# Kernel optimization log

Hardware: AMD Instinct MI355X
Metric: run time of the kernel (lower is better)

## Reference

```python
"""Hybrid bidirectional diffusion / flow-matching backbone over latent tokens with a context prefix.

Inputs:
  x      (BATCH, SEQ, D_MODEL)      noisy latent tokens, flattened grid, row = t // GRID_W, col = t % GRID_W
  c      (BATCH, D_MODEL)           per-sample conditioning (timestep + pooled condition)
  ctx    (BATCH, CTX_LEN, D_MODEL)  context tokens (un-noised prefix, no positions)
  c_ctx  (D_MODEL,)                 learned modulation vector for context tokens
  plus per-layer parameters (stacked per mixer type).
Layer i uses mixer (i mod 3): 0 = Fourier token mixing, 1 = bidirectional mLSTM, 2 = grouped-query
attention with 2-D axial rotary positions. Each layer: RMSNorm -> adaLN shift/scale -> mixer branch
(gated by SiLU path) -> out projection -> adaLN-gated residual add. Output: final RMSNorm of the
latent stream, shape (BATCH, SEQ, D_MODEL).
"""
import functools
import jax, jax.numpy as jnp
from jax import lax

D_MODEL = 2048
BATCH = 16
SEQ = 2048
DEPTH = 4

GRID_W = 64
CTX_LEN = 256
N_MIXERS = 3
EPS = 1e-6

F_GROUPS = 4
M_HEADS = 8
M_DQK = D_MODEL // (2 * M_HEADS)
M_DV = D_MODEL // M_HEADS
M_QK = M_HEADS * M_DQK
M_V = M_HEADS * M_DV
M_CHUNK = 64
M_IN = 2 * M_QK + 3 * M_V + 4 * M_HEADS
A_HEADS = 16
A_KV = 4
A_HD = 128
A_GROUP = A_HEADS // A_KV
A_Q = A_HEADS * A_HD
A_KVW = A_KV * A_HD
A_IN = 2 * A_Q + 2 * A_KVW
A_BLOCK = 128
A_ROT_AXIS = A_HD // 2
ROPE_THETA = 10000.0

N_FNET = (DEPTH + 2) // 3
N_MLSTM = (DEPTH + 1) // 3
N_ATTN = DEPTH // 3


def _rmsnorm(x, g):
    x32 = x.astype(jnp.float32)
    y = x32 * lax.rsqrt(jnp.mean(x32 * x32, axis=-1, keepdims=True) + EPS)
    return (y * g.astype(jnp.float32)).astype(x.dtype)


def _fourier_mix(h):
    B, T, D = h.shape
    hg = h.astype(jnp.float32).reshape(B, T, F_GROUPS, D // F_GROUPS)
    y = jnp.fft.fft2(hg, axes=(1, 3), norm='ortho').real
    return y.reshape(B, T, D).astype(h.dtype)


def _fnet_branch(h, w_gate, w_out):
    return (_fourier_mix(h) * jax.nn.silu(h @ w_gate)) @ w_out


def _mlstm_chunk(carry, xs, emit):
    C, n, m = carry
    q, k, v, ig, lf = xs
    L = lf.shape[-1]
    b = jnp.cumsum(lf, axis=-1)
    b_end = b[..., -1]
    g = b_end[..., None] - b + ig
    m_new = jnp.maximum(b_end + m, jnp.max(g, axis=-1))
    w = jnp.exp(g - m_new[..., None])
    decay = jnp.exp(b_end + m - m_new)
    C_new = decay[..., None, None] * C + jnp.einsum('bhsd,bhse->bhde', k * w[..., None], v)
    n_new = decay[..., None] * n + jnp.einsum('bhs,bhsd->bhd', w, k)
    if not emit:
        return (C_new, n_new, m_new), None
    order = jnp.tril(jnp.ones((L, L), dtype=bool))
    dmat = jnp.where(order, b[..., :, None] - b[..., None, :] + ig[..., None, :], -jnp.inf)
    inter = b + m[..., None]
    m_t = jnp.maximum(inter, jnp.max(dmat, axis=-1))
    s = jnp.einsum('bhtd,bhsd->bhts', q, k) * jnp.exp(dmat - m_t[..., None])
    a = jnp.exp(inter - m_t)
    num = a[..., None] * jnp.einsum('bhtd,bhde->bhte', q, C) + jnp.einsum('bhts,bhse->bhte', s, v)
    den = a * jnp.einsum('bhtd,bhd->bht', q, n) + jnp.sum(s, axis=-1)
    h = num / jnp.maximum(jnp.abs(den), jnp.exp(-m_t))[..., None]
    return (C_new, n_new, m_new), h


def _mlstm_scan(q, k, v, ig, lf, state, emit):
    B, NH, T, _ = q.shape
    nc = T // M_CHUNK

    def to_chunks(a):
        a = a.reshape(a.shape[:2] + (nc, M_CHUNK) + a.shape[3:])
        return jnp.moveaxis(a, 2, 0)

    xs = (to_chunks(q), to_chunks(k), to_chunks(v), to_chunks(ig), to_chunks(lf))
    state, h = lax.scan(functools.partial(_mlstm_chunk, emit=emit), state, xs)
    if emit:
        h = jnp.moveaxis(h, 0, 2).reshape(B, NH, T, M_DV)
    return state, h


def _mlstm_bidir(q, k, v, ig_f, lf_f, ig_b, lf_b, st_f, st_b, emit):
    st_f, h_f = _mlstm_scan(q, k, v, ig_f, lf_f, st_f, emit)
    flip = lambda a: jnp.flip(a, axis=2)
    st_b, h_b = _mlstm_scan(flip(q), flip(k), flip(v), flip(ig_b), flip(lf_b), st_b, emit)
    h = (h_f + flip(h_b)) if emit else None
    return st_f, st_b, h


def _mlstm_branch(h_lat, h_ctx, w_in, b_gate, hn, w_out, ctx_out):
    f32 = jnp.float32
    idx = [M_QK, 2 * M_QK, 2 * M_QK + M_V, 2 * M_QK + 2 * M_V, 2 * M_QK + 2 * M_V + 4 * M_HEADS]

    def project(h):
        B, T, _ = h.shape
        q, k, v, o, g, z = jnp.split(h @ w_in, idx, axis=-1)
        heads = lambda a, d: a.reshape(B, T, M_HEADS, d).transpose(0, 2, 1, 3).astype(f32)
        q = heads(q, M_DQK) * (M_DQK ** -0.5)
        k = heads(k, M_DQK)
        v = heads(v, M_DV)
        g = (g.astype(f32) + b_gate.astype(f32)).reshape(B, T, 4, M_HEADS).transpose(2, 0, 3, 1)
        ig_f, fg_f, ig_b, fg_b = g[0], g[1], g[2], g[3]
        scan_in = (q, k, v, ig_f, jax.nn.log_sigmoid(fg_f), ig_b, jax.nn.log_sigmoid(fg_b))
        return scan_in, o, z

    def finish(h, o, z):
        B, _, T, _ = h.shape
        h = h.transpose(0, 2, 1, 3)
        y = jax.nn.sigmoid(o.astype(f32)).reshape(B, T, M_HEADS, M_DV) * h
        y = _rmsnorm(y, hn.reshape(M_HEADS, M_DV)).reshape(B, T, M_V).astype(z.dtype)
        return (y * jax.nn.silu(z)) @ w_out

    B = h_ctx.shape[0]
    zero = (jnp.zeros((B, M_HEADS, M_DQK, M_DV), f32), jnp.zeros((B, M_HEADS, M_DQK), f32),
            jnp.zeros((B, M_HEADS), f32))
    ctx_in, o_c, z_c = project(h_ctx)
    st_f, st_b, h_c = _mlstm_bidir(*ctx_in, zero, zero, emit=ctx_out)
    lat_in, o_x, z_x = project(h_lat)
    _, _, h_x = _mlstm_bidir(*lat_in, st_f, st_b, emit=True)
    y_lat = finish(h_x, o_x, z_x)
    y_ctx = finish(h_c, o_c, z_c) if ctx_out else None
    return y_lat, y_ctx


def _rope_tables(T):
    rows = T // GRID_W
    r = jnp.repeat(jnp.arange(rows), GRID_W).astype(jnp.float32)
    col = jnp.tile(jnp.arange(GRID_W), rows).astype(jnp.float32)
    freqs = ROPE_THETA ** (-jnp.arange(0, A_ROT_AXIS, 2, dtype=jnp.float32) / A_ROT_AXIS)
    ang = jnp.concatenate([r[:, None] * freqs, col[:, None] * freqs], axis=-1)
    return jnp.cos(ang), jnp.sin(ang)


def _rope(x, cos, sin):
    x32 = x.astype(jnp.float32).reshape(x.shape[:-1] + (A_HD // 2, 2))
    x0, x1 = x32[..., 0], x32[..., 1]
    c = cos[None, :, None, :]
    s = sin[None, :, None, :]
    out = jnp.stack([x0 * c - x1 * s, x0 * s + x1 * c], axis=-1).reshape(x.shape)
    return out.astype(x.dtype)


def _attend(q, k, v):
    B, Tq = q.shape[:2]
    nb = Tq // A_BLOCK
    qb = jnp.moveaxis(q.reshape((B, nb, A_BLOCK) + q.shape[2:]), 1, 0)

    def one(qblk):
        s = jnp.einsum('bqkgd,bskd->bkgqs', qblk, k).astype(jnp.float32) * (A_HD ** -0.5)
        p = jax.nn.softmax(s, axis=-1).astype(v.dtype)
        return jnp.einsum('bkgqs,bskd->bqkgd', p, v)

    o = lax.map(one, qb)
    return jnp.moveaxis(o, 0, 1).reshape(B, Tq, A_Q)


def _attn_branch(h_lat, h_ctx, w_in, qn, kn, w_out, ctx_out):
    def project(h):
        B, T, _ = h.shape
        q, k, v, z = jnp.split(h @ w_in, [A_Q, A_Q + A_KVW, A_Q + 2 * A_KVW], axis=-1)
        q = _rmsnorm(q.reshape(B, T, A_HEADS, A_HD), qn)
        k = _rmsnorm(k.reshape(B, T, A_KV, A_HD), kn)
        v = v.reshape(B, T, A_KV, A_HD)
        return q, k, v, z

    group = lambda q: q.reshape(q.shape[:2] + (A_KV, A_GROUP, A_HD))
    qc, kc, vc, zc = project(h_ctx)
    qx, kx, vx, zx = project(h_lat)
    cos, sin = _rope_tables(h_lat.shape[1])
    qx = _rope(qx, cos, sin)
    kx = _rope(kx, cos, sin)
    k_all = jnp.concatenate([kx, kc], axis=1)
    v_all = jnp.concatenate([vx, vc], axis=1)
    y_lat = (_attend(group(qx), k_all, v_all) * jax.nn.silu(zx)) @ w_out
    y_ctx = ((_attend(group(qc), kc, vc) * jax.nn.silu(zc)) @ w_out) if ctx_out else None
    return y_lat, y_ctx


def setup_inputs(seed: int = 0) -> dict:
    key = jax.random.key(seed)
    ks = jax.random.split(key, 20)
    D = D_MODEL
    nrm = lambda k, shape, s: jax.random.normal(k, shape, jnp.float32) * s
    f_bias = jnp.linspace(3.0, 6.0, M_HEADS, dtype=jnp.float32)
    base = jnp.stack([jnp.zeros_like(f_bias), f_bias, jnp.zeros_like(f_bias), f_bias])
    b_gate = (base[None] + nrm(ks[11], (N_MLSTM, 4, M_HEADS), 0.1)).reshape(N_MLSTM, 4 * M_HEADS)
    return {
        'x': nrm(ks[0], (BATCH, SEQ, D), 1.0),
        'c': nrm(ks[1], (BATCH, D), 1.0),
        'ctx': nrm(ks[2], (BATCH, CTX_LEN, D), 1.0),
        'c_ctx': nrm(ks[3], (D,), 1.0),
        'ada_w': nrm(ks[4], (DEPTH, D, 3 * D), 0.5 * D ** -0.5),
        'ada_b': nrm(ks[5], (DEPTH, 3 * D), 0.01),
        'norm_g': 1.0 + nrm(ks[6], (DEPTH, D), 0.02),
        'fnet_w_gate': nrm(ks[7], (N_FNET, D, D), D ** -0.5),
        'fnet_w_out': nrm(ks[8], (N_FNET, D, D), D ** -0.5),
        'mlstm_w_in': nrm(ks[9], (N_MLSTM, D, M_IN), D ** -0.5),
        'mlstm_b_gate': b_gate,
        'mlstm_hn': 1.0 + nrm(ks[12], (N_MLSTM, M_V), 0.02),
        'mlstm_w_out': nrm(ks[13], (N_MLSTM, M_V, D), M_V ** -0.5),
        'attn_w_in': nrm(ks[14], (N_ATTN, D, A_IN), D ** -0.5),
        'attn_qn': 1.0 + nrm(ks[15], (N_ATTN, A_HD), 0.02),
        'attn_kn': 1.0 + nrm(ks[16], (N_ATTN, A_HD), 0.02),
        'attn_w_out': nrm(ks[17], (N_ATTN, A_Q, D), A_Q ** -0.5),
        'final_g': 1.0 + nrm(ks[18], (D,), 0.02),
    }


def reference(x, c, ctx, c_ctx, ada_w, ada_b, norm_g, fnet_w_gate, fnet_w_out, mlstm_w_in,
              mlstm_b_gate, mlstm_hn, mlstm_w_out, attn_w_in, attn_qn, attn_kn, attn_w_out, final_g):
    sc = jax.nn.silu(c)
    sc_ctx = jax.nn.silu(c_ctx)
    for i in range(DEPTH):
        kind = i % N_MIXERS
        j = i // N_MIXERS
        ctx_out = i != DEPTH - 1
        shift, scale, gate = jnp.split(sc @ ada_w[i] + ada_b[i], 3, axis=-1)
        hx = _rmsnorm(x, norm_g[i]) * (1.0 + scale[:, None]) + shift[:, None]
        hc = None
        if ctx_out or kind != 0:
            shift_c, scale_c, gate_c = jnp.split(sc_ctx @ ada_w[i] + ada_b[i], 3, axis=-1)
            hc = _rmsnorm(ctx, norm_g[i]) * (1.0 + scale_c) + shift_c
        if kind == 0:
            y_x = _fnet_branch(hx, fnet_w_gate[j], fnet_w_out[j])
            y_c = _fnet_branch(hc, fnet_w_gate[j], fnet_w_out[j]) if ctx_out else None
        elif kind == 1:
            y_x, y_c = _mlstm_branch(hx, hc, mlstm_w_in[j], mlstm_b_gate[j], mlstm_hn[j],
                                     mlstm_w_out[j], ctx_out)
        else:
            y_x, y_c = _attn_branch(hx, hc, attn_w_in[j], attn_qn[j], attn_kn[j],
                                    attn_w_out[j], ctx_out)
        x = x + gate[:, None] * y_x
        if ctx_out:
            ctx = ctx + gate_c * y_c
    return _rmsnorm(x, final_g)
```

## Files before the change

kernel.hip:

```cpp
#include <hip/hip_runtime.h>
#include <hip/hip_cooperative_groups.h>
#include <cstdio>
#include <cstdint>
namespace cg = cooperative_groups;

#define LAS __attribute__((address_space(3)))
#define DI __device__ __forceinline__
typedef unsigned short bf16_t;
typedef short bf16x8 __attribute__((ext_vector_type(8)));
typedef short s16x4 __attribute__((ext_vector_type(4)));
typedef float f32x2 __attribute__((ext_vector_type(2)));
typedef float f32x4 __attribute__((ext_vector_type(4)));
typedef float f32x16 __attribute__((ext_vector_type(16)));
typedef unsigned u32x2 __attribute__((ext_vector_type(2)));
typedef unsigned u32x4 __attribute__((ext_vector_type(4)));
typedef __bf16 bf16v2 __attribute__((ext_vector_type(2)));

constexpr int DM = 2048, NB = 16, TL = 2048, TC = 256, TB = TL + TC, NTOK = NB * TB;
constexpr int NWAVES = 8, NTHREADS = 512;
constexpr float EPS = 1e-6f;
constexpr int MOD_LD = 3 * DM;
constexpr int M_WA_ROWS = 6400, M_WB_ROWS = 3072;
constexpr size_t MiB = 1u << 20;
constexpr size_t WS_MOD = 0;
constexpr size_t MOD_BYTES = (size_t)4 * 17 * MOD_LD * 4;
constexpr size_t WS_WFG = 2 * MiB, WS_WFO = 18 * MiB, WS_WMA = 34 * MiB, WS_WMB = 59 * MiB, WS_WMO = 71 * MiB, WS_WAI = 79 * MiB, WS_WAO = 99 * MiB;
constexpr size_t WS_DC = 107 * MiB, WS_DT = 108 * MiB, WS_DT2 = 124 * MiB, WS_CTXS = 125 * MiB, WS_H = 157 * MiB, WS_SCR = 301 * MiB;
constexpr size_t WS_END = 1024 * MiB;
constexpr size_t F_G = 0, F_PQX = 144 * MiB, F_PQC = 400 * MiB, F_A1 = 432 * MiB, F_NYQ = 496 * MiB;
constexpr size_t M_Q = 0, M_K = 72 * MiB, M_KVT = 144 * MiB, M_G32 = 360 * MiB, M_HF = 365 * MiB, M_HB = 509 * MiB, M_SO = 0, M_SZ = 144 * MiB;
constexpr size_t A_Q = 0, A_K = 144 * MiB, A_V = 180 * MiB, A_SZ = 216 * MiB;
static_assert(WS_SCR + M_HB + 144 * MiB <= WS_END, "ws map");
constexpr int LDS_BYTES = 147456 + 1024;

DI unsigned pk2(float a, float b) { f32x2 v = {a, b}; return __builtin_bit_cast(unsigned, __builtin_convertvector(v, bf16v2)); }
DI float bf_lo(unsigned w) { return __uint_as_float(w << 16); }
DI float bf_hi(unsigned w) { return __uint_as_float(w & 0xffff0000u); }
DI float wave_sum(float v) {
#pragma unroll
    for (int o = 1; o < 64; o <<= 1) v += __shfl_xor(v, o);
    return v;
}
DI int otid(int wv) { int t; asm volatile("v_mbcnt_lo_u32_b32 %0, -1, 0\n\tv_mbcnt_hi_u32_b32 %0, -1, %0" : "=v"(t)); return wv * 64 + t; }
DI float siluf(float x) { return x / (1.f + __expf(-x)); }
DI float sigmf(float x) { return 1.f / (1.f + __expf(-x)); }
DI void st_bf16x8(bf16_t* p, f32x4 a, f32x4 b) { u32x4 w = {pk2(a[0], a[1]), pk2(a[2], a[3]), pk2(b[0], b[1]), pk2(b[2], b[3])}; *(u32x4*)p = w; }
DI void ld_bf16x8(const bf16_t* p, f32x4& a, f32x4& b) { const u32x4 w = *(const u32x4*)p; a = (f32x4){bf_lo(w.x), bf_hi(w.x), bf_lo(w.y), bf_hi(w.y)}; b = (f32x4){bf_lo(w.z), bf_hi(w.z), bf_lo(w.w), bf_hi(w.w)}; }

struct Args { const float* in[18]; float* out; unsigned char* ws; int ph_lo, ph_hi; };

namespace pg8 {
constexpr int BM = 256, BK = 64, HALF = 128, HTB = HALF * BK * 2, NXCD = 8;
DI int lds_byte(int r, int c) { const int st = (r >> 4) * 2 + (c >> 5), rr = r & 15, cc = c & 31, ob = rr * 64 + cc * 2; return st * 1024 + (ob ^ (((ob >> 9) & 1) << 5)); }
DI void stage_rc(int b, int& R, int& C) { const int st = b / 1024, sb = b % 1024, swz = sb ^ (((sb >> 9) & 1) << 5); R = (st >> 1) * 16 + swz / 64; C = (st & 1) * 32 + (swz % 64) / 2; }
DI int perm32(int rho) { const int n = rho >> 4, i = rho & 15; return 8 * (i >> 2) + 4 * n + (i & 3); }
struct Unit { const char* a; const char* b; int i0, i1, i2; };
DI int xcd_remap(int L, int total) { const int q = total / NXCD, r = total % NXCD, xcd = L % NXCD, off = L / NXCD; return (xcd < r ? xcd * (q + 1) : r * (q + 1) + (xcd - r) * q) + off; }

template <class Desc, class Epi>
DI void gemm_phase(LAS unsigned char* lds, const Desc& D, const Epi& E, int wv) {
    const int tid = otid(wv), wid = __builtin_amdgcn_readfirstlane(tid >> 6), lane = tid & 63, wr = wid >> 2, wc = wid & 3, fr = lane & 15, fq = lane >> 4;
    const int G = gridDim.x, c = blockIdx.x, total = D.total;
    const int K = D.K, nt = K / BK;
    unsigned voffA[2], voffB[2];
#pragma unroll
    for (int i = 0; i < 2; ++i) { int R, C; stage_rc(tid * 16 + i * 8192, R, C); const int Rb = (R & ~31) + perm32(R & 31);
        voffA[i] = (unsigned)(R * D.lda + C) * 2u; voffB[i] = (unsigned)(Rb * D.ldb + C) * 2u; }
    const size_t kstep = (size_t)(BK * 2);
    const size_t hstepA = (size_t)HALF * D.lda * 2, hstepB = (size_t)HALF * D.ldb * 2;
    const unsigned ldsw = (unsigned)wid * 1024u;
    const int aoff = lds_byte(wr * 64 + fr, fq * 8), boff = lds_byte(wc * 32 + fr, fq * 8);
#define PG8_SA(b, h) (((b) * 2 + (h)) * HTB)
#define PG8_SB(b, h) ((4 + (b) * 2 + (h)) * HTB)
#define PG8_STAGE(bufoff, gbase, voff) do { _Pragma("unroll") for (int _i = 0; _i < 2; ++_i) \
        __builtin_amdgcn_global_load_lds((const unsigned*)((const char*)(gbase) + (voff)[_i]), (LAS unsigned*)(lds + (bufoff) + ldsw + _i * 8192), 16, 0, 0); } while (0)
#define PG8_LDA(dst, b, h) do { _Pragma("unroll") for (int m = 0; m < 4; ++m) _Pragma("unroll") for (int k = 0; k < 2; ++k) dst[m][k] = *(const LAS bf16x8*)(lds + PG8_SA(b, h) + aoff + m * 2048 + k * 1024); } while (0)
#define PG8_LDB(dst, b, h) do { _Pragma("unroll") for (int n = 0; n < 2; ++n) _Pragma("unroll") for (int k = 0; k < 2; ++k) dst[n][k] = *(const LAS bf16x8*)(lds + PG8_SB(b, h) + boff + n * 2048 + k * 1024); } while (0)
#define PG8_MMA(ai, bj, At, Bt) do { __builtin_amdgcn_s_setprio(1); _Pragma("unroll") for (int m = 0; m < 4; ++m) _Pragma("unroll") for (int n = 0; n < 2; ++n) _Pragma("unroll") for (int k = 0; k < 2; ++k) \
        acc[ai][bj][m][n] = __builtin_amdgcn_mfma_f32_16x16x32_bf16(Bt[n][k], At[m][k], acc[ai][bj][m][n], 0, 0, 0); __builtin_amdgcn_s_setprio(0); } while (0)
#define PG8_WAIT_V(n) asm volatile("s_waitcnt vmcnt(" #n ")" ::: "memory")
#define PG8_WAIT_L(n) asm volatile("s_waitcnt lgkmcnt(" #n ")" ::: "memory")
#define PG8_BAR __builtin_amdgcn_s_barrier()
// ... 235 lines not shown
        pg8::Unit u; u.a = (const char*)(A + (size_t)pm * 256 * DM); u.b = (const char*)(B + (size_t)pn * 256 * DM); u.i0 = pm; u.i1 = pn; u.i2 = 0; return u;
    }
};
struct DescChan {
    const bf16_t* DC; const bf16_t* H; int lda, ldb, K, total;
    DI void init(const bf16_t* DC_, const bf16_t* H_, bool lat) { DC = DC_; H = H_; lda = 512; ldb = DM; K = 512; total = lat ? 2048 : 2304; }
    DI pg8::Unit unit(int idx) const {
        pg8::Unit u; int b, g, mt, nt, toff;
        if (idx < 2048) { mt = idx % 4; nt = (idx / 4) % 8; g = (idx / 32) % 4; b = idx / 128; toff = nt * 256; u.i2 = nt; }
        else { const int j = idx - 2048; mt = j % 4; g = (j / 4) % 4; b = j / 16; toff = TL; u.i2 = 8; }
        u.a = (const char*)(DC + (size_t)mt * 256 * 512); u.b = (const char*)(H + ((size_t)b * TB + toff) * DM + g * 512); u.i0 = b * 4 + g; u.i1 = mt; return u;
    }
};
struct DescT {
    const bf16_t* DT; const bf16_t* PQ; int nMt; int lda, ldb, K, total;
    DI void init(const bf16_t* DT_, const bf16_t* PQ_, int ld, int Kd, int coff, int nMt_) { DT = DT_ + coff; PQ = PQ_ + coff; nMt = nMt_; lda = ld; ldb = ld; K = Kd; total = NB * nMt_ * 8; }
    DI pg8::Unit unit(int idx) const {
        const int mt = idx % nMt, nt = (idx / nMt) % 8, b = idx / (nMt * 8);
        pg8::Unit u; u.a = (const char*)(DT + (size_t)mt * 256 * lda); u.b = (const char*)(PQ + ((size_t)b * DM + nt * 256) * ldb); u.i0 = b; u.i1 = mt; u.i2 = nt; return u;
    }
};

DI void resid_store(const Args& A, int layer, int pm, int row_l, int col, const float* modl, f32x4 v0, f32x4 v1) {
    const int b = pm / 9, tt = pm % 9;
    const float* gp = modl + (size_t)(tt < 8 ? b : 16) * MOD_LD + 2 * DM + col;
    const f32x4 g0 = *(const f32x4*)gp, g1 = *(const f32x4*)(gp + 4);
    const float* src; float* dst;
    if (tt < 8) { const size_t off = ((size_t)b * TL + tt * 256 + row_l) * DM + col; src = (layer == 0 ? A.in[0] : (const float*)A.out) + off; dst = A.out + off; }
    else { const size_t off = ((size_t)b * TC + row_l) * DM + col; src = (layer == 0 ? A.in[2] : (const float*)(A.ws + WS_CTXS)) + off; dst = (float*)(A.ws + WS_CTXS) + off; }
    const f32x4 x0 = *(const f32x4*)src, x1 = *(const f32x4*)(src + 4);
    *(f32x4*)dst = x0 + g0 * v0; *(f32x4*)(dst + 4) = x1 + g1 * v1;
}

DI void fnet_layer(const Args& A, LAS unsigned char* lds, cg::grid_group& grid, int layer, int j, bool latonly, int wv) {
    unsigned char* ws = A.ws;
    const bf16_t* H = (const bf16_t*)(ws + WS_H); bf16_t* U = (bf16_t*)(ws + WS_H);
    bf16_t* Gt = (bf16_t*)(ws + WS_SCR + F_G); bf16_t* PQX = (bf16_t*)(ws + WS_SCR + F_PQX); bf16_t* PQC = (bf16_t*)(ws + WS_SCR + F_PQC);
    norm_phase(A, layer, latonly, wv);
    grid.sync();
    {
        DescPlain D; D.init(H, (const bf16_t*)(ws + WS_WFG) + (size_t)j * DM * DM, 8, latonly);
        auto E = [=](const pg8::Unit& u, int row_l, int col_l, f32x4 v0, f32x4 v1) {
            f32x4 a, b;
#pragma unroll
            for (int q = 0; q < 4; ++q) { a[q] = siluf(v0[q]); b[q] = siluf(v1[q]); }
            st_bf16x8(Gt + ((size_t)u.i0 * 256 + row_l) * DM + u.i1 * 256 + col_l, a, b);
        };
        pg8::gemm_phase(lds, D, E, wv);
    }
    {
        DescChan D; D.init((const bf16_t*)(ws + WS_DC), H, latonly);
        auto E = [=](const pg8::Unit& u, int row_l, int col_l, f32x4 v0, f32x4 v1) {
            const int b = u.i0 >> 2, g = u.i0 & 3, mt = u.i1, half = mt >> 1, ch = g * 512 + (mt & 1) * 256 + row_l;
            bf16_t* dst = (u.i2 < 8) ? PQX + ((size_t)b * DM + ch) * 4096 + half * 2048 + u.i2 * 256 + col_l
                                     : PQC + ((size_t)b * DM + ch) * 512 + half * 256 + col_l;
            st_bf16x8(dst, v0, v1);
        };
        pg8::gemm_phase(lds, D, E, wv);
    }
    grid.sync();
    bf16_t* A1 = (bf16_t*)(ws + WS_SCR + F_A1); float* NYQ = (float*)(ws + WS_SCR + F_NYQ);
    {
        const int tid = otid(wv), lane = tid & 63;
        for (int rr = blockIdx.x * NWAVES + wv; rr < NB * DM; rr += gridDim.x * NWAVES) {
            const bf16_t* pr = PQX + (size_t)rr * 4096; float acc = 0.f;
#pragma unroll
            for (int q = 0; q < 4; ++q) { f32x4 a, b; ld_bf16x8(pr + (q * 64 + lane) * 8, a, b); acc += (a[0] - a[1]) + (a[2] - a[3]) + (b[0] - b[1]) + (b[2] - b[3]); }
            acc = wave_sum(acc);
            if (lane == 0) NYQ[rr] = acc * 0.022097086912079608f;
        }
    }
    {
        DescT D; D.init((const bf16_t*)(ws + WS_DT), PQX, 4096, 2048, 0, 4);
        auto E = [=](const pg8::Unit& u, int row_l, int col_l, f32x4 v0, f32x4 v1) {
            st_bf16x8(A1 + ((size_t)u.i0 * 1024 + u.i1 * 256 + row_l) * DM + u.i2 * 256 + col_l, v0, v1);
        };
        pg8::gemm_phase(lds, D, E, wv);
    }
    grid.sync();
    {
        DescT D; D.init((const bf16_t*)(ws + WS_DT), PQX, 4096, 2048, 2048, 4);
        auto E = [=](const pg8::Unit& u, int row_l, int col_l, f32x4 v0, f32x4 v1) {
            const int k = u.i1 * 256 + row_l, col = u.i2 * 256 + col_l;
            f32x4 a0, a1; ld_bf16x8(A1 + ((size_t)u.i0 * 1024 + k) * DM + col, a0, a1);
            const size_t off = ((size_t)u.i0 * TB + k) * DM + col;
            f32x4 g0, g1; ld_bf16x8(Gt + off, g0, g1);
            st_bf16x8(U + off, (a0 + v0) * g0, (a1 + v1) * g1);
            const size_t off2 = ((size_t)u.i0 * TB + (k == 0 ? 1024 : TL - k)) * DM + col;
            ld_bf16x8(Gt + off2, g0, g1);
            if (k == 0) { const float* nq = NYQ + (size_t)u.i0 * DM + col; a0 = *(const f32x4*)nq; a1 = *(const f32x4*)(nq + 4); v0 = (f32x4){0.f, 0.f, 0.f, 0.f}; v1 = v0; }
            st_bf16x8(U + off2, (a0 - v0) * g0, (a1 - v1) * g1);
        };
        pg8::gemm_phase(lds, D, E, wv);
    }
    if (!latonly) {
        DescT D; D.init((const bf16_t*)(ws + WS_DT2), PQC, 512, 512, 0, 1);
        auto E = [=](const pg8::Unit& u, int row_l, int col_l, f32x4 v0, f32x4 v1) {
            const size_t off = ((size_t)u.i0 * TB + TL + row_l) * DM + u.i2 * 256 + col_l;
            f32x4 g0, g1; ld_bf16x8(Gt + off, g0, g1);
            st_bf16x8(U + off, v0 * g0, v1 * g1);
        };
        pg8::gemm_phase(lds, D, E, wv);
    }
    grid.sync();
    {
        DescPlain D; D.init(U, (const bf16_t*)(ws + WS_WFO) + (size_t)j * DM * DM, 8, latonly);
        const float* modl = (const float*)(ws + WS_MOD) + (size_t)layer * 17 * MOD_LD;
        auto E = [=](const pg8::Unit& u, int row_l, int col_l, f32x4 v0, f32x4 v1) { resid_store(A, layer, u.i0, row_l, u.i1 * 256 + col_l, modl, v0, v1); };
        pg8::gemm_phase(lds, D, E, wv);
    }
    grid.sync();
}


namespace att {
constexpr int D = 128, NW = 8, QBLK = 32, KVBLK = 64;
constexpr float SCALE = 0.088388347648318440f;
constexpr float THR = 8.f;
constexpr int LDQ = 2048, LDK = 512;
constexpr size_t SHM_V = KVBLK * D * 2, SHM_K = KVBLK * D * 2;
typedef float f32x8 __attribute__((ext_vector_type(8)));
#define KSWZ(row, colB) ((row) * 256 + ((colB) ^ (((row) & 7) << 4)))
#define SBAR() __builtin_amdgcn_sched_barrier(0)
DI int crow(int r, int hi) { return (r & 3) + 8 * (r >> 2) + 4 * hi; }
DI unsigned cvtpk(float lo, float hi) { unsigned r; asm volatile("v_cvt_pk_bf16_f32 %0, %1, %2" : "=v"(r) : "v"(lo), "v"(hi)); return r; }
DI void partialSM(f32x16& p0, f32x16& p1, float& m_reg, float& mn, float& alpha) {
  constexpr float C = SCALE * 1.4426950408889634f;
  float pmax = p0[0];
#pragma unroll
  for (int r = 1; r < 16; ++r) pmax = fmaxf(pmax, p0[r]);
#pragma unroll
  for (int r = 0; r < 16; ++r) pmax = fmaxf(pmax, p1[r]);
  { auto rr = __builtin_amdgcn_permlane32_swap(__float_as_uint(pmax), __float_as_uint(pmax), false, false);
    pmax = fmaxf(__uint_as_float(rr[0]), __uint_as_float(rr[1])); }
  if (__builtin_expect(__all(pmax - m_reg <= THR / SCALE), 1)) { mn = m_reg; alpha = 1.f; }
  else { mn = fmaxf(m_reg, pmax); alpha = __builtin_amdgcn_exp2f((m_reg - mn) * C); m_reg = mn; }
  float mnC = -mn * C;
#pragma unroll
  for (int r = 0; r < 16; ++r) p0[r] = fmaf(p0[r], C, mnC);
#pragma unroll
  for (int r = 0; r < 16; ++r) p1[r] = fmaf(p1[r], C, mnC);
#pragma unroll
  for (int r = 0; r < 16; ++r) p0[r] = __builtin_amdgcn_exp2f(p0[r]);
}
// ... 118 lines not shown
    const float* qn = A.in[14]; const float* kn = A.in[15];
    const int sub = lane >> 4, l16 = lane & 15, e0 = l16 * 8;
    const long NIT = (long)NTOK * 20;
    for (long it = ((long)blockIdx.x * NWAVES + wave) * 4 + sub; it < NIT; it += (long)G * NWAVES * 4) {
        const int row = (int)(it / 20), hj = (int)(it % 20);
        bf16_t* p = (hj < 16) ? Q + (size_t)row * 2048 + hj * 128 + e0 : Kb + (size_t)row * 512 + (hj - 16) * 128 + e0;
        const float* wn = (hj < 16 ? qn : kn) + e0;
        f32x4 a, b; ld_bf16x8(p, a, b);
        float ss = 0.f;
#pragma unroll
        for (int q = 0; q < 4; ++q) ss += a[q] * a[q] + b[q] * b[q];
        ss += __shfl_xor(ss, 1); ss += __shfl_xor(ss, 2); ss += __shfl_xor(ss, 4); ss += __shfl_xor(ss, 8);
        const float rs = 1.0f / sqrtf(ss * (1.f / 128.f) + EPS);
        const f32x4 w0 = *(const f32x4*)wn, w1 = *(const f32x4*)(wn + 4);
        a = a * rs * w0; b = b * rs * w1;
        const int t = row % TB;
        if (t < TL) {
            const float pos = (l16 < 8) ? (float)(t >> 6) : (float)(t & 63);
            float y[8] = {a[0], a[1], a[2], a[3], b[0], b[1], b[2], b[3]};
#pragma unroll
            for (int pp = 0; pp < 4; ++pp) {
                const int fi = (4 * l16 + pp) & 31;
                const float ang = pos * exp2f(-(float)fi * 0.41524101186092029f);
                const float cs = cosf(ang), sn = sinf(ang);
                const float x0 = y[2 * pp], x1 = y[2 * pp + 1];
                y[2 * pp] = x0 * cs - x1 * sn; y[2 * pp + 1] = x0 * sn + x1 * cs;
            }
            a = (f32x4){y[0], y[1], y[2], y[3]}; b = (f32x4){y[4], y[5], y[6], y[7]};
        }
        st_bf16x8(p, a, b);
    }
}

DI void attn_layer(const Args& A, LAS unsigned char* lds, char* lds_gen, cg::grid_group& grid, int layer, int wv) {
    unsigned char* ws = A.ws;
    const bf16_t* H = (const bf16_t*)(ws + WS_H); bf16_t* U = (bf16_t*)(ws + WS_H);
    bf16_t* Q = (bf16_t*)(ws + WS_SCR + A_Q); bf16_t* Kb = (bf16_t*)(ws + WS_SCR + A_K); bf16_t* Vb = (bf16_t*)(ws + WS_SCR + A_V); bf16_t* SZ = (bf16_t*)(ws + WS_SCR + A_SZ);
    norm_phase(A, layer, false, wv);
    grid.sync();
    {
        DescPlain D; D.init(H, (const bf16_t*)(ws + WS_WAI), 20, false);
        auto E = [=](const pg8::Unit& u, int row_l, int col_l, f32x4 v0, f32x4 v1) {
            const size_t row = (size_t)u.i0 * 256 + row_l; const int pn = u.i1;
            if (pn < 8) st_bf16x8(Q + row * 2048 + pn * 256 + col_l, v0, v1);
            else if (pn < 10) st_bf16x8(Kb + row * 512 + (pn - 8) * 256 + col_l, v0, v1);
            else if (pn < 12) st_bf16x8(Vb + row * 512 + (pn - 10) * 256 + col_l, v0, v1);
            else { f32x4 a, b;
#pragma unroll
                for (int q = 0; q < 4; ++q) { a[q] = siluf(v0[q]); b[q] = siluf(v1[q]); }
                st_bf16x8(SZ + row * 2048 + (pn - 12) * 256 + col_l, a, b); }
        };
        pg8::gemm_phase(lds, D, E, wv);
    }
    grid.sync();
    qknorm_phase(A, wv);
    grid.sync();
    {
        const int G = gridDim.x, c = blockIdx.x;
        for (long L = c; L < 2048; L += G) {
            const int u = pg8::xcd_remap((int)L, 2048);
            const int b = u / 128, rem = u % 128, kvh = rem / 32, g = (rem / 8) % 4, qb = rem % 8, h = kvh * 4 + g;
            const size_t qoff = ((size_t)b * TB + qb * 256) * 2048 + h * 128, koff = ((size_t)b * TB) * 512 + kvh * 128;
            att::attn_dense_body(Q + qoff, Kb + koff, Vb + koff, SZ + qoff, U + qoff, TB, lds_gen, wv);
        }
        for (int u = c; u < 256; u += G) {
            const int b = u / 16, h = u % 16, kvh = h / 4;
            const size_t qoff = ((size_t)b * TB + TL) * 2048 + h * 128, koff = ((size_t)b * TB + TL) * 512 + kvh * 128;
            att::attn_dense_body(Q + qoff, Kb + koff, Vb + koff, SZ + qoff, U + qoff, TC, lds_gen, wv);
        }
    }
    grid.sync();
    {
        DescPlain D; D.init(U, (const bf16_t*)(ws + WS_WAO), 8, false);
        const float* modl = (const float*)(ws + WS_MOD) + (size_t)layer * 17 * MOD_LD;
        auto E = [=](const pg8::Unit& u, int row_l, int col_l, f32x4 v0, f32x4 v1) { resid_store(A, layer, u.i0, row_l, u.i1 * 256 + col_l, modl, v0, v1); };
        pg8::gemm_phase(lds, D, E, wv);
    }
    grid.sync();
}


struct DescKVT {
    const bf16_t* WB; const bf16_t* H; int lda, ldb, K, total;
    DI void init(const bf16_t* WB_, const bf16_t* H_) { WB = WB_; H = H_; lda = DM; ldb = DM; K = DM; total = 12 * 144; }
    DI pg8::Unit unit(int idx) const { const int mt = idx % 12, nt = idx / 12; pg8::Unit u; u.a = (const char*)(WB + (size_t)mt * 256 * DM); u.b = (const char*)(H + (size_t)nt * 256 * DM); u.i0 = mt; u.i1 = nt; u.i2 = 0; return u; }
};
namespace ml {
#define MFMA32(a, b, c) __builtin_amdgcn_mfma_f32_32x32x16_bf16((a), (b), (c), 0, 0, 0)
#define LFENCE() asm volatile("s_waitcnt lgkmcnt(0)" ::: "memory")
DI int crow(int reg, int h) { return (reg & 3) + 8 * (reg >> 2) + 4 * h; }
DI bf16x8 ldperm(const bf16_t* p) { const s16x4 lo = *(const s16x4*)p, hi = *(const s16x4*)(p + 8); return __builtin_shufflevector(lo, hi, 0, 1, 2, 3, 4, 5, 6, 7); }
DI bf16x8 pack_step(const f32x16& x, int s) { u32x4 p = {pk2(x[8 * s], x[8 * s + 1]), pk2(x[8 * s + 2], x[8 * s + 3]), pk2(x[8 * s + 4], x[8 * s + 5]), pk2(x[8 * s + 6], x[8 * s + 7])}; return __builtin_bit_cast(bf16x8, p); }
DI float bfs(short h) { return __uint_as_float(((unsigned)(unsigned short)h) << 16); }

constexpr int SC_Q = 0, SC_K = 16384, SC_KT = 32768, SC_BUF = 49152, SC_WAVE = 2 * SC_BUF, SC_WAVE_BYTES = 6144;
DI bf16x8 ldsfrag(const LAS unsigned char* buf, unsigned o) { const s16x4 lo = *(const LAS s16x4*)(buf + o), hi = *(const LAS s16x4*)(buf + (o ^ 16u)); return __builtin_shufflevector(lo, hi, 0, 1, 2, 3, 4, 5, 6, 7); }
DI void scan_phase(const Args& A, LAS unsigned char* lds, int wv) {
    const int wave = wv;
    LAS float* wl = (LAS float*)(lds + SC_WAVE + wave * SC_WAVE_BYTES);
    LAS unsigned char* hst = lds + SC_WAVE + wave * SC_WAVE_BYTES + 2048;
    unsigned char* ws = A.ws;
    const bf16_t* Qg = (const bf16_t*)(ws + WS_SCR + M_Q); const bf16_t* Kg = (const bf16_t*)(ws + WS_SCR + M_K); const bf16_t* KVT = (const bf16_t*)(ws + WS_SCR + M_KVT);
    const float* G32 = (const float*)(ws + WS_SCR + M_G32); const float* bg = A.in[10];
#define SC_POS0(j) (dir == 0 ? ((j) < 4 ? TL + 64 * (j) : 64 * ((j) - 4)) : ((j) < 4 ? TL + 64 * (3 - (j)) : 64 * (35 - (j))))
#define SC_DMA(bufi, p0) do { const int tj_ = otid(wv); _Pragma("unroll") for (int i_ = 0; i_ < 2; ++i_) { const int sl_ = i_ * 512 + tj_; \
        { const int row_ = sl_ >> 4, c_ = (sl_ & 15) ^ (row_ & 15); const size_t go_ = (size_t)((p0) + row_) * 1024 + c_ * 8; \
          __builtin_amdgcn_global_load_lds((const unsigned*)(Qu + go_), (LAS unsigned*)(lds + (bufi) * SC_BUF + SC_Q + i_ * 8192 + wave * 1024), 16, 0, 0); \
          __builtin_amdgcn_global_load_lds((const unsigned*)(Ku + go_), (LAS unsigned*)(lds + (bufi) * SC_BUF + SC_K + i_ * 8192 + wave * 1024), 16, 0, 0); } \
        { const int d_ = sl_ >> 3, c_ = (sl_ & 7) ^ ((d_ >> 1) & 7); \
          __builtin_amdgcn_global_load_lds((const unsigned*)(KTu + (size_t)d_ * TB + (p0) + c_ * 8), (LAS unsigned*)(lds + (bufi) * SC_BUF + SC_KT + i_ * 8192 + wave * 1024), 16, 0, 0); } } } while (0)
    for (int item = blockIdx.x; item < 256; item += gridDim.x) {
// ... 136 lines not shown
        asm volatile("s_waitcnt vmcnt(0)" ::: "memory"); __builtin_amdgcn_s_barrier();
    }
#undef SC_DMA
#undef SC_POS0
}
#undef MFMA32
#undef LFENCE
}

DI void mlstm_finish_phase(const Args& A, int wv) {
    const int tid = otid(wv), lane = tid & 63, wave = tid >> 6, G = gridDim.x;
    unsigned char* ws = A.ws;
    const bf16_t* HF = (const bf16_t*)(ws + WS_SCR + M_HF); const bf16_t* HB = (const bf16_t*)(ws + WS_SCR + M_HB);
    const bf16_t* SO = (const bf16_t*)(ws + WS_SCR + M_SO); const bf16_t* SZ = (const bf16_t*)(ws + WS_SCR + M_SZ);
    bf16_t* U = (bf16_t*)(ws + WS_H); const float* hn = A.in[11];
    const int sub = lane >> 5, e0 = (lane & 31) * 8;
    const long NIT = (long)NTOK * 8;
    for (long it = ((long)blockIdx.x * NWAVES + wave) * 2 + sub; it < NIT; it += (long)G * NWAVES * 2) {
        const size_t off = (size_t)(it >> 3) * DM + (int)(it & 7) * 256 + e0;
        f32x4 f0, f1, b0, b1, o0, o1, z0, z1;
        ld_bf16x8(HF + off, f0, f1); ld_bf16x8(HB + off, b0, b1); ld_bf16x8(SO + off, o0, o1); ld_bf16x8(SZ + off, z0, z1);
        f32x4 y0 = o0 * (f0 + b0), y1 = o1 * (f1 + b1);
        float ss = 0.f;
#pragma unroll
        for (int q = 0; q < 4; ++q) ss += y0[q] * y0[q] + y1[q] * y1[q];
        ss += __shfl_xor(ss, 1); ss += __shfl_xor(ss, 2); ss += __shfl_xor(ss, 4); ss += __shfl_xor(ss, 8); ss += __shfl_xor(ss, 16);
        const float rs = 1.0f / sqrtf(ss * (1.f / 256.f) + EPS);
        const float* hp = hn + (int)(it & 7) * 256 + e0;
        const f32x4 h0 = *(const f32x4*)hp, h1 = *(const f32x4*)(hp + 4);
        st_bf16x8(U + off, y0 * rs * h0 * z0, y1 * rs * h1 * z1);
    }
}

DI void mlstm_layer(const Args& A, LAS unsigned char* lds, cg::grid_group& grid, int layer, int wv) {
    unsigned char* ws = A.ws;
    const bf16_t* H = (const bf16_t*)(ws + WS_H); bf16_t* U = (bf16_t*)(ws + WS_H);
    bf16_t* Q = (bf16_t*)(ws + WS_SCR + M_Q); bf16_t* Kb = (bf16_t*)(ws + WS_SCR + M_K); bf16_t* KVT = (bf16_t*)(ws + WS_SCR + M_KVT);
    float* G32 = (float*)(ws + WS_SCR + M_G32); bf16_t* SO = (bf16_t*)(ws + WS_SCR + M_SO); bf16_t* SZ = (bf16_t*)(ws + WS_SCR + M_SZ);
    norm_phase(A, layer, false, wv);
    grid.sync();
    {
        DescPlain D; D.init(H, (const bf16_t*)(ws + WS_WMA), 9, false);
        auto E = [=](const pg8::Unit& u, int row_l, int col_l, f32x4 v0, f32x4 v1) {
            const size_t row = (size_t)u.i0 * 256 + row_l; const int pn = u.i1;
            if (pn < 4) st_bf16x8(Q + row * 1024 + pn * 256 + col_l, v0 * 0.088388347648318440f, v1 * 0.088388347648318440f);
            else if (pn < 8) st_bf16x8(Kb + row * 1024 + (pn - 4) * 256 + col_l, v0, v1);
            else if (col_l < 32) { *(f32x4*)(G32 + row * 32 + col_l) = v0; *(f32x4*)(G32 + row * 32 + col_l + 4) = v1; }
        };
        pg8::gemm_phase(lds, D, E, wv);
    }
    {
        DescKVT D; D.init((const bf16_t*)(ws + WS_WMB), H);
        auto E = [=](const pg8::Unit& u, int row_l, int col_l, f32x4 v0, f32x4 v1) {
            const int bb = u.i1 / 9, s0 = (u.i1 % 9) * 256;
            st_bf16x8(KVT + ((size_t)bb * 3072 + u.i0 * 256 + row_l) * TB + s0 + col_l, v0, v1);
        };
        pg8::gemm_phase(lds, D, E, wv);
    }
    grid.sync();
    ml::scan_phase(A, lds, wv);
    grid.sync();
    {
        DescPlain D; D.init(H, (const bf16_t*)(ws + WS_WMA) + (size_t)2304 * DM, 16, false);
        auto E = [=](const pg8::Unit& u, int row_l, int col_l, f32x4 v0, f32x4 v1) {
            const size_t row = (size_t)u.i0 * 256 + row_l; const int pn = u.i1; f32x4 a, b;
            if (pn < 8) {
#pragma unroll
                for (int q = 0; q < 4; ++q) { a[q] = sigmf(v0[q]); b[q] = sigmf(v1[q]); }
                st_bf16x8(SO + row * DM + pn * 256 + col_l, a, b);
            } else {
#pragma unroll
                for (int q = 0; q < 4; ++q) { a[q] = siluf(v0[q]); b[q] = siluf(v1[q]); }
                st_bf16x8(SZ + row * DM + (pn - 8) * 256 + col_l, a, b);
            }
        };
        pg8::gemm_phase(lds, D, E, wv);
    }
    grid.sync();
    mlstm_finish_phase(A, wv);
    grid.sync();
    {
        DescPlain D; D.init(U, (const bf16_t*)(ws + WS_WMO), 8, false);
        const float* modl = (const float*)(ws + WS_MOD) + (size_t)layer * 17 * MOD_LD;
        auto E = [=](const pg8::Unit& u, int row_l, int col_l, f32x4 v0, f32x4 v1) { resid_store(A, layer, u.i0, row_l, u.i1 * 256 + col_l, modl, v0, v1); };
        pg8::gemm_phase(lds, D, E, wv);
    }
    grid.sync();
}

__global__ void __launch_bounds__(NTHREADS, 2) fwd_megakernel(Args A) {
    extern __shared__ __attribute__((aligned(16))) unsigned char lds_raw[];
    LAS unsigned char* lds = (LAS unsigned char*)lds_raw;
    cg::grid_group grid = cg::this_grid();
    const int wv = __builtin_amdgcn_readfirstlane(threadIdx.x >> 6);
    prep_phase(A, lds, wv);
    grid.sync();
    fnet_layer(A, lds, grid, 0, 0, false, wv);
    mlstm_layer(A, lds, grid, 1, wv);
    attn_layer(A, lds, (char*)lds_raw, grid, 2, wv);
    fnet_layer(A, lds, grid, 3, 1, true, wv);
    final_norm_phase(A, nullptr, wv);
}

extern "C" void kernel_launch(void* const* d_in, const int* in_sizes, int n_in, void* d_out, int out_size, void* d_ws, size_t ws_size, hipStream_t stream) {
    static int grid = 0;
    if (grid == 0) {
        if (n_in != 18 || ws_size < WS_END) { fprintf(stderr, "kernel_launch: unexpected n_in %d / ws_size %zu (need %zu)\n", n_in, ws_size, (size_t)WS_END); grid = -1; return; }
        int dev = 0, cus = 0, per_cu = 0;
        hipGetDevice(&dev);
        hipDeviceGetAttribute(&cus, hipDeviceAttributeMultiprocessorCount, dev);
        if (hipFuncSetAttribute((const void*)fwd_megakernel, hipFuncAttributeMaxDynamicSharedMemorySize, LDS_BYTES) != hipSuccess) { fprintf(stderr, "kernel_launch: hipFuncSetAttribute failed\n"); grid = -1; return; }
        if (hipOccupancyMaxActiveBlocksPerMultiprocessor(&per_cu, (const void*)fwd_megakernel, NTHREADS, LDS_BYTES) != hipSuccess || per_cu < 1) { fprintf(stderr, "kernel_launch: occupancy query failed (%d)\n", per_cu); per_cu = 1; }
        (void)hipGetLastError();
        grid = cus * per_cu;
        fprintf(stderr, "kernel_launch: grid %d (cus %d x %d)\n", grid, cus, per_cu);
    }
    if (grid < 0) return;
    hipMemsetAsync((char*)d_ws + WS_MOD, 0, MOD_BYTES, stream);
    Args a{};
    for (int i = 0; i < 18; ++i) a.in[i] = (const float*)d_in[i];
    a.out = (float*)d_out; a.ws = (unsigned char*)d_ws; a.ph_lo = 0; a.ph_hi = 100;
    void* args[] = {&a};
    hipError_t e = hipLaunchCooperativeKernel((const void*)fwd_megakernel, dim3(grid), dim3(NTHREADS), args, LDS_BYTES, stream);
    if (e != hipSuccess) fprintf(stderr, "kernel_launch: cooperative launch failed: %s (grid %d)\n", hipGetErrorString(e), grid);
}
```

Before: 7.670 ms.

## Replace cooperative grid syncs with hierarchical per-XCD atomic barrier

Swaps cg::grid_group::sync for a custom two-level barrier. Blocks first arrive on a per-XCD counter, then one leader per XCD arrives on a top-level counter, so cross-die atomic traffic during each of the roughly twenty phase barriers is reduced. Counters live in a zeroed workspace region that the memset now covers. The barrier includes a spin cap and a timeout flag, which adds risk of a silent early exit or memory-ordering bugs in exchange for cheaper synchronisation.

Result: faster. 7.381 ms (-3.8%).

```diff
diff --git a/kernel.hip b/kernel.hip
--- a/kernel.hip
+++ b/kernel.hip
@@ -24,6 +24,7 @@
 constexpr size_t MiB = 1u << 20;
 constexpr size_t WS_MOD = 0;
 constexpr size_t MOD_BYTES = (size_t)4 * 17 * MOD_LD * 4;
+constexpr size_t WS_BAR = 1792 * 1024, ZERO_BYTES = 2 * MiB;
 constexpr size_t WS_WFG = 2 * MiB, WS_WFO = 18 * MiB, WS_WMA = 34 * MiB, WS_WMB = 59 * MiB, WS_WMO = 71 * MiB, WS_WAI = 79 * MiB, WS_WAO = 99 * MiB;
 constexpr size_t WS_DC = 107 * MiB, WS_DT = 108 * MiB, WS_DT2 = 124 * MiB, WS_CTXS = 125 * MiB, WS_H = 157 * MiB, WS_SCR = 301 * MiB;
 constexpr size_t WS_END = 1024 * MiB;
@@ -48,6 +49,75 @@
 DI void ld_bf16x8(const bf16_t* p, f32x4& a, f32x4& b) { const u32x4 w = *(const u32x4*)p; a = (f32x4){bf_lo(w.x), bf_hi(w.x), bf_lo(w.y), bf_hi(w.y)}; b = (f32x4){bf_lo(w.z), bf_hi(w.z), bf_lo(w.w), bf_hi(w.w)}; }
 
 struct Args { const float* in[18]; float* out; unsigned char* ws; int ph_lo, ph_hi; };
+
+#define XB_TMO      128
+#define XB_XCNT(j)  (256  + 64 * (j))
+#define XB_XSUB(j)  (1280 + 64 * (j))
+#define XB_XGEN(j)  (2304 + 64 * (j))
+#define XB_TOP      3328
+#define XB_TOPGEN   3392
+#define XCD_BAR_WORDS 3456
+#define XB_SPIN_CAP (1u << 18)
+
+__device__ __forceinline__ unsigned xb_ld(unsigned* p)              { return __hip_atomic_load(p, __ATOMIC_RELAXED, __HIP_MEMORY_SCOPE_AGENT); }
+__device__ __forceinline__ unsigned xb_add(unsigned* p, unsigned v) { return __hip_atomic_fetch_add(p, v, __ATOMIC_RELAXED, __HIP_MEMORY_SCOPE_AGENT); }
+__device__ __forceinline__ unsigned xb_xcc_id() { return (unsigned)__builtin_amdgcn_s_getreg((3 << 11) | 20) & 0xFu; }
+#define XB_SPIN(cond, bar) do { unsigned _sp = 0; while (cond) { __builtin_amdgcn_s_sleep(1); \
+    if ((++_sp & 255u) == 0u) { if (xb_ld(&(bar)[XB_TMO])) break; if (_sp > XB_SPIN_CAP) { atomicAdd(&(bar)[XB_TMO], 1u); break; } } } } while (0)
+
+struct XcdBarrier {
+    unsigned* bar; unsigned x;
+    volatile LAS unsigned* st;
+};
+
+__device__ __forceinline__ XcdBarrier xcd_barrier_post(unsigned* bar, volatile LAS unsigned* st, int wv) {
+    XcdBarrier b; b.bar = bar; b.x = xb_xcc_id(); b.st = st;
+    if (otid(wv) == 0) (void)xb_add(&bar[XB_XCNT(b.x)], 1u);
+    return b;
+}
+__device__ __forceinline__ void xcd_barrier_complete(unsigned* bar, unsigned x, unsigned& nloc, unsigned& nx) {
+    const unsigned G = gridDim.x * gridDim.y * gridDim.z;
+    unsigned sum, cnt, mine, sp = 0u;
+    for (;;) {
+        sum = 0u; cnt = 0u; mine = 0u;
+#pragma unroll
+        for (unsigned j = 0; j < 16; ++j) { const unsigned c = xb_ld(&bar[XB_XCNT(j)]); sum += c; cnt += (c > 0u) ? 1u : 0u; mine = (j == x) ? c : mine; }
+        if (sum == G) break;
+        __builtin_amdgcn_s_sleep(1);
+        if ((++sp & 255u) == 0u) { if (xb_ld(&bar[XB_TMO])) break; if (sp > XB_SPIN_CAP) { atomicAdd(&bar[XB_TMO], 1u); break; } }
+    }
+    nloc = mine > 0u ? mine : 1u; nx = cnt > 0u ? cnt : 1u;
+}
+
+__device__ __forceinline__ void xcd_barrier(const XcdBarrier& b, int wv) {
+    asm volatile("s_waitcnt vmcnt(0)" ::: "memory");
+    __syncthreads();
+    if (otid(wv) == 0) {
+        unsigned* bar = b.bar;
+        __builtin_amdgcn_s_waitcnt(0);
+        unsigned nloc = b.st[0], nx = b.st[1];
+        if (nloc == 0u) { xcd_barrier_complete(bar, b.x, nloc, nx); b.st[0] = nloc; b.st[1] = nx; }
+        const unsigned old = xb_add(&bar[XB_XSUB(b.x)], 1u);
+        const unsigned gen = old / nloc;
+        if (old + 1u == (gen + 1u) * nloc) {
+            __builtin_amdgcn_fence(__ATOMIC_RELEASE, "agent");
+            asm volatile("s_waitcnt vmcnt(0)" ::: "memory");
+            const unsigned og = xb_add(&bar[XB_TOP], 1u);
+            const unsigned tg = og / nx;
+            if (og + 1u == (tg + 1u) * nx) xb_add(&bar[XB_TOPGEN], 1u);
+            else XB_SPIN(xb_ld(&bar[XB_TOPGEN]) == tg, bar);
+            __builtin_amdgcn_fence(__ATOMIC_ACQUIRE, "agent");
+            xb_add(&bar[XB_XGEN(b.x)], 1u);
+            asm volatile("s_waitcnt vmcnt(0)" ::: "memory");
+        } else {
+            XB_SPIN(xb_ld(&bar[XB_XGEN(b.x)]) == gen, bar);
+            __builtin_amdgcn_fence(__ATOMIC_ACQUIRE, "agent");
+            asm volatile("s_waitcnt vmcnt(0)" ::: "memory");
+        }
+    }
+    __syncthreads();
+}
+
 
 namespace pg8 {
 constexpr int BM = 256, BK = 64, HALF = 128, HTB = HALF * BK * 2, NXCD = 8;
@@ -349,12 +419,12 @@
     *(f32x4*)dst = x0 + g0 * v0; *(f32x4*)(dst + 4) = x1 + g1 * v1;
 }
 
-DI void fnet_layer(const Args& A, LAS unsigned char* lds, cg::grid_group& grid, int layer, int j, bool latonly, int wv) {
+DI void fnet_layer(const Args& A, LAS unsigned char* lds, const XcdBarrier& gbar, int layer, int j, bool latonly, int wv) {
     unsigned char* ws = A.ws;
     const bf16_t* H = (const bf16_t*)(ws + WS_H); bf16_t* U = (bf16_t*)(ws + WS_H);
     bf16_t* Gt = (bf16_t*)(ws + WS_SCR + F_G); bf16_t* PQX = (bf16_t*)(ws + WS_SCR + F_PQX); bf16_t* PQC = (bf16_t*)(ws + WS_SCR + F_PQC);
     norm_phase(A, layer, latonly, wv);
-    grid.sync();
+    xcd_barrier(gbar, wv);
     {
         DescPlain D; D.init(H, (const bf16_t*)(ws + WS_WFG) + (size_t)j * DM * DM, 8, latonly);
         auto E = [=](const pg8::Unit& u, int row_l, int col_l, f32x4 v0, f32x4 v1) {
@@ -375,7 +445,7 @@
         };
         pg8::gemm_phase(lds, D, E, wv);
     }
-    grid.sync();
+    xcd_barrier(gbar, wv);
     bf16_t* A1 = (bf16_t*)(ws + WS_SCR + F_A1); float* NYQ = (float*)(ws + WS_SCR + F_NYQ);
     {
         const int tid = otid(wv), lane = tid & 63;
@@ -394,7 +464,7 @@
         };
         pg8::gemm_phase(lds, D, E, wv);
     }
-    grid.sync();
+    xcd_barrier(gbar, wv);
     {
         DescT D; D.init((const bf16_t*)(ws + WS_DT), PQX, 4096, 2048, 2048, 4);
         auto E = [=](const pg8::Unit& u, int row_l, int col_l, f32x4 v0, f32x4 v1) {
@@ -419,14 +489,14 @@
         };
         pg8::gemm_phase(lds, D, E, wv);
     }
-    grid.sync();
+    xcd_barrier(gbar, wv);
     {
         DescPlain D; D.init(U, (const bf16_t*)(ws + WS_WFO) + (size_t)j * DM * DM, 8, latonly);
         const float* modl = (const float*)(ws + WS_MOD) + (size_t)layer * 17 * MOD_LD;
         auto E = [=](const pg8::Unit& u, int row_l, int col_l, f32x4 v0, f32x4 v1) { resid_store(A, layer, u.i0, row_l, u.i1 * 256 + col_l, modl, v0, v1); };
         pg8::gemm_phase(lds, D, E, wv);
     }
-    grid.sync();
+    xcd_barrier(gbar, wv);
 }
 
 
@@ -611,12 +681,12 @@
     }
 }
 
-DI void attn_layer(const Args& A, LAS unsigned char* lds, char* lds_gen, cg::grid_group& grid, int layer, int wv) {
+DI void attn_layer(const Args& A, LAS unsigned char* lds, char* lds_gen, const XcdBarrier& gbar, int layer, int wv) {
     unsigned char* ws = A.ws;
     const bf16_t* H = (const bf16_t*)(ws + WS_H); bf16_t* U = (bf16_t*)(ws + WS_H);
     bf16_t* Q = (bf16_t*)(ws + WS_SCR + A_Q); bf16_t* Kb = (bf16_t*)(ws + WS_SCR + A_K); bf16_t* Vb = (bf16_t*)(ws + WS_SCR + A_V); bf16_t* SZ = (bf16_t*)(ws + WS_SCR + A_SZ);
     norm_phase(A, layer, false, wv);
-    grid.sync();
+    xcd_barrier(gbar, wv);
     {
         DescPlain D; D.init(H, (const bf16_t*)(ws + WS_WAI), 20, false);
         auto E = [=](const pg8::Unit& u, int row_l, int col_l, f32x4 v0, f32x4 v1) {
@@ -631,9 +701,9 @@
         };
         pg8::gemm_phase(lds, D, E, wv);
     }
-    grid.sync();
+    xcd_barrier(gbar, wv);
     qknorm_phase(A, wv);
-    grid.sync();
+    xcd_barrier(gbar, wv);
     {
         const int G = gridDim.x, c = blockIdx.x;
         for (long L = c; L < 2048; L += G) {
@@ -648,14 +718,14 @@
             att::attn_dense_body(Q + qoff, Kb + koff, Vb + koff, SZ + qoff, U + qoff, TC, lds_gen, wv);
         }
     }
-    grid.sync();
+    xcd_barrier(gbar, wv);
     {
         DescPlain D; D.init(U, (const bf16_t*)(ws + WS_WAO), 8, false);
         const float* modl = (const float*)(ws + WS_MOD) + (size_t)layer * 17 * MOD_LD;
         auto E = [=](const pg8::Unit& u, int row_l, int col_l, f32x4 v0, f32x4 v1) { resid_store(A, layer, u.i0, row_l, u.i1 * 256 + col_l, modl, v0, v1); };
         pg8::gemm_phase(lds, D, E, wv);
     }
-    grid.sync();
+    xcd_barrier(gbar, wv);
 }
 
 
@@ -858,13 +928,13 @@
     }
 }
 
-DI void mlstm_layer(const Args& A, LAS unsigned char* lds, cg::grid_group& grid, int layer, int wv) {
+DI void mlstm_layer(const Args& A, LAS unsigned char* lds, const XcdBarrier& gbar, int layer, int wv) {
     unsigned char* ws = A.ws;
     const bf16_t* H = (const bf16_t*)(ws + WS_H); bf16_t* U = (bf16_t*)(ws + WS_H);
     bf16_t* Q = (bf16_t*)(ws + WS_SCR + M_Q); bf16_t* Kb = (bf16_t*)(ws + WS_SCR + M_K); bf16_t* KVT = (bf16_t*)(ws + WS_SCR + M_KVT);
     float* G32 = (float*)(ws + WS_SCR + M_G32); bf16_t* SO = (bf16_t*)(ws + WS_SCR + M_SO); bf16_t* SZ = (bf16_t*)(ws + WS_SCR + M_SZ);
     norm_phase(A, layer, false, wv);
-    grid.sync();
+    xcd_barrier(gbar, wv);
     {
         DescPlain D; D.init(H, (const bf16_t*)(ws + WS_WMA), 9, false);
         auto E = [=](const pg8::Unit& u, int row_l, int col_l, f32x4 v0, f32x4 v1) {
@@ -883,9 +953,9 @@
         };
         pg8::gemm_phase(lds, D, E, wv);
     }
-    grid.sync();
+    xcd_barrier(gbar, wv);
     ml::scan_phase(A, lds, wv);
-    grid.sync();
+    xcd_barrier(gbar, wv);
     {
         DescPlain D; D.init(H, (const bf16_t*)(ws + WS_WMA) + (size_t)2304 * DM, 16, false);
         auto E = [=](const pg8::Unit& u, int row_l, int col_l, f32x4 v0, f32x4 v1) {
@@ -902,16 +972,16 @@
         };
         pg8::gemm_phase(lds, D, E, wv);
     }
-    grid.sync();
+    xcd_barrier(gbar, wv);
     mlstm_finish_phase(A, wv);
-    grid.sync();
+    xcd_barrier(gbar, wv);
     {
         DescPlain D; D.init(U, (const bf16_t*)(ws + WS_WMO), 8, false);
         const float* modl = (const float*)(ws + WS_MOD) + (size_t)layer * 17 * MOD_LD;
         auto E = [=](const pg8::Unit& u, int row_l, int col_l, f32x4 v0, f32x4 v1) { resid_store(A, layer, u.i0, row_l, u.i1 * 256 + col_l, modl, v0, v1); };
         pg8::gemm_phase(lds, D, E, wv);
     }
-    grid.sync();
+    xcd_barrier(gbar, wv);
 }
 
 __global__ void __launch_bounds__(NTHREADS, 2) fwd_megakernel(Args A) {
@@ -919,12 +989,16 @@
     LAS unsigned char* lds = (LAS unsigned char*)lds_raw;
     cg::grid_group grid = cg::this_grid();
     const int wv = __builtin_amdgcn_readfirstlane(threadIdx.x >> 6);
+    volatile LAS unsigned* bst = (volatile LAS unsigned*)(lds + 147456);
+    if (otid(wv) < 2) bst[otid(wv)] = 0u;
+    __syncthreads();
+    const XcdBarrier gbar = xcd_barrier_post((unsigned*)(A.ws + WS_BAR), bst, wv);
     prep_phase(A, lds, wv);
     grid.sync();
-    fnet_layer(A, lds, grid, 0, 0, false, wv);
-    mlstm_layer(A, lds, grid, 1, wv);
-    attn_layer(A, lds, (char*)lds_raw, grid, 2, wv);
-    fnet_layer(A, lds, grid, 3, 1, true, wv);
+    fnet_layer(A, lds, gbar, 0, 0, false, wv);
+    mlstm_layer(A, lds, gbar, 1, wv);
+    attn_layer(A, lds, (char*)lds_raw, gbar, 2, wv);
+    fnet_layer(A, lds, gbar, 3, 1, true, wv);
     final_norm_phase(A, nullptr, wv);
 }
 
@@ -942,7 +1016,7 @@
         fprintf(stderr, "kernel_launch: grid %d (cus %d x %d)\n", grid, cus, per_cu);
     }
     if (grid < 0) return;
-    hipMemsetAsync((char*)d_ws + WS_MOD, 0, MOD_BYTES, stream);
+    (void)hipMemsetAsync((char*)d_ws + WS_MOD, 0, ZERO_BYTES, stream);
     Args a{};
     for (int i = 0; i < 18; ++i) a.in[i] = (const float*)d_in[i];
     a.out = (float*)d_out; a.ws = (unsigned char*)d_ws; a.ph_lo = 0; a.ph_hi = 100;
```
